# Optimization experiments

Measured on AMD Instinct MI355X. Metric: run time of the kernel, lower is better.

## Reference

```python
import jax
import jax.numpy as jnp
from jax import lax

D_MODEL = 2048
BATCH = 16
SEQ = 2048
DEPTH = 4

GRID_W = 64
CTX_LEN = 256
N_MIXERS = 2
N_RWKV = (DEPTH + N_MIXERS - 1) // N_MIXERS
N_MLSTM = DEPTH // N_MIXERS
N_DIRS = 2
NORM_EPS = 1e-6

RWKV_HEAD = 64
RWKV_HEADS = D_MODEL // RWKV_HEAD
DECAY_LORA = 96
ICLR_LORA = 96
VRES_LORA = 64
GATE_LORA = 256
RWKV_GN_EPS = RWKV_HEAD * 1e-5

MLSTM_HEADS = 8
MLSTM_DV = D_MODEL // MLSTM_HEADS
MLSTM_DK = MLSTM_DV // 2
MLSTM_QK = MLSTM_HEADS * MLSTM_DK
MLSTM_V = MLSTM_HEADS * MLSTM_DV
MLSTM_PROJ = 2 * MLSTM_QK + 2 * MLSTM_V + N_DIRS * 2 * MLSTM_HEADS
CHUNK = 64
GATE_CAP = 15.0

D_FF = ((8 * D_MODEL + 767) // 768) * 256


def _rmsnorm(x, g):
    x32 = x.astype(jnp.float32)
    y = x32 * lax.rsqrt(jnp.mean(x32 * x32, axis=-1, keepdims=True) + NORM_EPS)
    return (y * g.astype(jnp.float32)).astype(x.dtype)


def _head_layernorm(y, n_heads, eps):
    shp = y.shape
    y32 = y.astype(jnp.float32).reshape(shp[:-1] + (n_heads, shp[-1] // n_heads))
    mu = jnp.mean(y32, axis=-1, keepdims=True)
    var = jnp.mean(jnp.square(y32 - mu), axis=-1, keepdims=True)
    return ((y32 - mu) * lax.rsqrt(var + eps)).reshape(shp)


def _grid_shift(h):
    b, t, d = h.shape
    rows = t // GRID_W
    q = d // 4
    g = h.reshape(b, rows, GRID_W, d)
    left = jnp.pad(g[:, :, :-1, :q], ((0, 0), (0, 0), (1, 0), (0, 0)))
    right = jnp.pad(g[:, :, 1:, q:2 * q], ((0, 0), (0, 0), (0, 1), (0, 0)))
    up = jnp.pad(g[:, :-1, :, 2 * q:3 * q], ((0, 0), (1, 0), (0, 0), (0, 0)))
    down = jnp.pad(g[:, 1:, :, 3 * q:], ((0, 0), (0, 1), (0, 0), (0, 0)))
    return jnp.concatenate([left, right, up, down], axis=-1).reshape(b, t, d)


def _seq_shift(h):
    half = h.shape[-1] // 2
    prev = jnp.pad(h[:, :-1, :half], ((0, 0), (1, 0), (0, 0)))
    nxt = jnp.pad(h[:, 1:, half:], ((0, 0), (0, 1), (0, 0)))
    return jnp.concatenate([prev, nxt], axis=-1)


def _dwconv_grid(u, w, bias):
    b, t, ch = u.shape
    rows = t // GRID_W
    y = lax.conv_general_dilated(u.reshape(b, rows, GRID_W, ch), w[:, :, None, :].astype(u.dtype),
                                 (1, 1), 'SAME', dimension_numbers=('NHWC', 'HWIO', 'NHWC'),
                                 feature_group_count=ch)
    return y.reshape(b, t, ch) + bias


def _dwconv_seq(u, w, bias):
    ch = u.shape[-1]
    y = lax.conv_general_dilated(u, w[:, None, :].astype(u.dtype), (1,), 'SAME',
                                 dimension_numbers=('NWC', 'WIO', 'NWC'), feature_group_count=ch)
    return y + bias


def _to_dirs(c_fwd, x_fwd, c_bwd, x_bwd):
    fwd = jnp.concatenate([c_fwd, x_fwd], axis=1)
    bwd = jnp.concatenate([jnp.flip(c_bwd, 1), jnp.flip(x_bwd, 1)], axis=1)
    return jnp.stack([fwd, bwd], axis=0)


def _from_dirs(y, l):
    yf, yb = y[0], y[1]
    return (yf[:, :l] + jnp.flip(yb[:, :l], 1), yf[:, l:] + jnp.flip(yb[:, l:], 1))


def _swiglu(h, w_in, w_out):
    u = h @ w_in
    return (jax.nn.silu(u[..., :D_FF]) * u[..., D_FF:]) @ w_out


def _rwkv7_scan(r, decay, k, v, z, b):
    nz, nb, tt, nh, n = r.shape
    tfirst = lambda a: jnp.moveaxis(a, 2, 0).astype(jnp.float32)

    def step(s, inp):
        r_t, w_t, k_t, v_t, z_t, b_t = inp
        sz = jnp.einsum('zbhvk,zbhk->zbhv', s, z_t)
        s = s * w_t[..., None, :] + sz[..., :, None] * b_t[..., None, :] + v_t[..., :, None] * k_t[..., None, :]
        return s, jnp.einsum('zbhvk,zbhk->zbhv', s, r_t)

    s0 = jnp.zeros((nz, nb, nh, n, n), jnp.float32)
    _, y = lax.scan(step, s0, (tfirst(r), tfirst(decay), tfirst(k), tfirst(v), tfirst(z), tfirst(b)))
    return jnp.moveaxis(y, 0, 2)


def _rwkv7_project(h, xx, p, v_first):
    xr, xw, xk, xv, xa, xg = [h + xx * p['mu'][n] for n in range(6)]
    r = xr @ p['w_r']
    k = xk @ p['w_k']
    v = xv @ p['w_v']
    if v_first is not None:
        v = v + (v_first - v) * jax.nn.sigmoid(p['v0'] + (xv @ p['v1']) @ p['v2'])
    w_pre = p['w0'][:, None, None, :] + jnp.einsum(
        'zbtr,zrd->zbtd', jnp.tanh(jnp.einsum('btd,zdr->zbtr', xw, p['w1'])), p['w2'])
    decay = jnp.exp(-jnp.exp(-jax.nn.softplus(-w_pre.astype(jnp.float32)) - 0.5))
    a = jax.nn.sigmoid(p['a0'][:, None, None, :] + jnp.einsum(
        'zbtr,zrd->zbtd', jnp.einsum('btd,zdr->zbtr', xa, p['a1']), p['a2']))
    g = jax.nn.sigmoid(xg @ p['g1']) @ p['g2']
    kk = (k * p['k_k']).astype(jnp.float32).reshape(k.shape[:-1] + (RWKV_HEADS, RWKV_HEAD))
    kk = (kk / jnp.maximum(jnp.linalg.norm(kk, axis=-1, keepdims=True), 1e-12)).reshape(k.shape).astype(k.dtype)
    k_mod = k * (1 + (a - 1) * p['k_a'])
    return r, decay, k_mod, v, -kk, kk * a, g


def _rwkv7_mixer(hx, hc, p, v_first, need_ctx):
    nb, t, d = hx.shape
    l = hc.shape[1]
    vf_c, vf_x = (None, None) if v_first is None else v_first
    rx, dx, kx, vx, zx, bx, gx = _rwkv7_project(hx, _grid_shift(hx) - hx, p, vf_x)
    rc, dc, kc, vc, zc, bc, gc = _rwkv7_project(hc, _seq_shift(hc) - hc, p, vf_c)
    heads = lambda a: a.reshape(a.shape[:-1] + (RWKV_HEADS, RWKV_HEAD))
    shared = lambda u_c, u_x: heads(_to_dirs(u_c, u_x, u_c, u_x))
    split = lambda u_c, u_x: heads(_to_dirs(u_c[0], u_x[0], u_c[1], u_x[1]))
    y = _rwkv7_scan(shared(rc, rx), split(dc, dx), split(kc, kx), shared(vc, vx), shared(zc, zx), split(bc, bx))
    y_c, y_x = _from_dirs(y.reshape(N_DIRS, nb, l + t, d), l)

    def readout(y_s, r, k_mod, v, g):
        yn = _head_layernorm(y_s, RWKV_HEADS, RWKV_GN_EPS) * p['ln_w'] + p['ln_b']
        rk = heads(r[None] * k_mod * p['r_k'].reshape(-1)).sum(-1).sum(0)
        bonus = (rk[..., None] * heads(v)).reshape(v.shape)
        return ((yn + bonus) * g).astype(hx.dtype) @ p['w_o']

    out_x = readout(y_x, rx, kx, vx, gx)
    out_c = readout(y_c, rc, kc, vc, gc) if need_ctx else None
    return out_x, out_c, (vc, vx)


def _mlstm_chunkwise(q, k, v, ig, lf):
    nz, nb, tt, nh, dk = q.shape
    dv = v.shape[-1]
    nc = tt // CHUNK

    def chunks(a):
        a = a.astype(jnp.float32).reshape((nz, nb, nc, CHUNK, nh) + a.shape[4:])
        return jnp.swapaxes(jnp.moveaxis(a, 2, 0), 3, 4)

    causal = jnp.tril(jnp.ones((CHUNK, CHUNK), dtype=bool))

    def step(carry, inp):
        c_st, n_st, m_st = carry
        qc, kc, vc, ic, fc = inp
        bcum = jnp.cumsum(fc, axis=-1)
        log_d = jnp.where(causal, bcum[..., :, None] - bcum[..., None, :] + ic[..., None, :], -jnp.inf)
        log_inter = bcum + m_st[..., None]
        m_t = jnp.maximum(log_inter, jnp.max(log_d, axis=-1))
        s = jnp.einsum('zbhtd,zbhjd->zbhtj', qc, kc) * jnp.exp(log_d - m_t[..., None])
        w_inter = jnp.exp(log_inter - m_t)
        num = w_inter[..., None] * jnp.einsum('zbhtd,zbhde->zbhte', qc, c_st) + jnp.einsum('zbhtj,zbhje->zbhte', s, vc)
        den = w_inter * jnp.einsum('zbhtd,zbhd->zbht', qc, n_st) + jnp.sum(s, axis=-1)
        h_out = num / jnp.maximum(jnp.abs(den), jnp.exp(-m_t))[..., None]
        b_end = bcum[..., -1]
        a_j = b_end[..., None] - bcum + ic
        m_new = jnp.maximum(b_end + m_st, jnp.max(a_j, axis=-1))
        wk = jnp.exp(a_j - m_new[..., None])[..., None] * kc
        dec = jnp.exp(b_end + m_st - m_new)
        c_st = dec[..., None, None] * c_st + jnp.einsum('zbhjd,zbhje->zbhde', wk, vc)
        n_st = dec[..., None] * n_st + jnp.sum(wk, axis=-2)
        return (c_st, n_st, m_new), h_out

    init = (jnp.zeros((nz, nb, nh, dk, dv), jnp.float32), jnp.zeros((nz, nb, nh, dk), jnp.float32),
            jnp.zeros((nz, nb, nh), jnp.float32))
    _, hs = lax.scan(step, init, (chunks(q), chunks(k), chunks(v), chunks(ig), chunks(lf)))
    hs = jnp.moveaxis(jnp.swapaxes(hs, 3, 4), 0, 2)
    return hs.reshape(nz, nb, tt, nh, dv).astype(v.dtype)


def _mlstm_mixer(hx, hc, p, need_ctx):
    nb, t, d = hx.shape
    l = hc.shape[1]

    def project(h, conv):
        u = h @ p['w_in']
        qk = jax.nn.silu(conv(u[..., :2 * MLSTM_QK]))
        v = u[..., 2 * MLSTM_QK:2 * MLSTM_QK + MLSTM_V]
        o = u[..., 2 * MLSTM_QK + MLSTM_V:2 * MLSTM_QK + 2 * MLSTM_V]
        gates = u[..., 2 * MLSTM_QK + 2 * MLSTM_V:].reshape(u.shape[:-1] + (N_DIRS, 2, MLSTM_HEADS)) + p['b_gate']
        gates = GATE_CAP * jnp.tanh(gates.astype(jnp.float32) / GATE_CAP)
        q = qk[..., :MLSTM_QK] * (MLSTM_DK ** -0.5)
        k = qk[..., MLSTM_QK:]
        return q, k, v, o, gates[..., 0, :], jax.nn.log_sigmoid(gates[..., 1, :])

    qx, kx, vx, ox, ix, fx = project(hx, lambda a: _dwconv_grid(a, p['conv_w'], p['conv_b']))
    qc, kc, vc, oc, ic, fc = project(hc, lambda a: _dwconv_seq(a, p['conv_w'][1], p['conv_b']))
    hd = lambda a, dh: a.reshape(a.shape[:-1] + (MLSTM_HEADS, dh))
    q = hd(_to_dirs(qc, qx, qc, qx), MLSTM_DK)
    k = hd(_to_dirs(kc, kx, kc, kx), MLSTM_DK)
    v = hd(_to_dirs(vc, vx, vc, vx), MLSTM_DV)
    ig = _to_dirs(ic[:, :, 0], ix[:, :, 0], ic[:, :, 1], ix[:, :, 1])
    lf = _to_dirs(fc[:, :, 0], fx[:, :, 0], fc[:, :, 1], fx[:, :, 1])
    h = _mlstm_chunkwise(q, k, v, ig, lf).reshape(N_DIRS, nb, l + t, MLSTM_V)
    h_c, h_x = _from_dirs(h, l)

    def readout(h_s, o):
        hn = _head_layernorm(h_s, MLSTM_HEADS, NORM_EPS) * p['norm_w']
        return (hn * jax.nn.sigmoid(o.astype(jnp.float32))).astype(hx.dtype) @ p['w_out']

    out_x = readout(h_x, ox)
    out_c = readout(h_c, oc) if need_ctx else None
    return out_x, out_c


def setup_inputs(seed: int = 0) -> dict:
    key = jax.random.key(seed)
    ks = iter(jax.random.split(key, 64))
    d = D_MODEL
    na, nbl = N_RWKV, N_MLSTM
    nrm = lambda shape, scale: jax.random.normal(next(ks), shape, jnp.float32) * scale
# ... rest of the reference not shown
```

## Files before the change

kernel.hip:

```cpp
#include <hip/hip_runtime.h>
#include <cstdio>
#include <cstdint>

#define LAS __attribute__((address_space(3)))
#define GAS __attribute__((address_space(1)))
typedef unsigned short bf16_t;
typedef short bf16x8 __attribute__((ext_vector_type(8)));
typedef short bf16x4 __attribute__((ext_vector_type(4)));
typedef float f32x4 __attribute__((ext_vector_type(4)));
typedef float f32x2 __attribute__((ext_vector_type(2)));
typedef unsigned u32x4 __attribute__((ext_vector_type(4)));
typedef unsigned u32x2 __attribute__((ext_vector_type(2)));
#define LDS_WAIT() asm volatile("s_waitcnt lgkmcnt(0)" ::: "memory")
#define VM_WAIT() asm volatile("s_waitcnt vmcnt(0)" ::: "memory")

constexpr int D = 2048, NB = 16, SEQ = 2048, CTXL = 256, SROW = 2304, T = NB * SROW;
constexpr int NGRP = 2, BG = 8, TG = BG * SROW;
constexpr int DFF = 5632;
constexpr int RH = 32;
constexpr int MH = 8, MDV = 256, MDK = 128, MPROJ = 6176, ULD = 6144;
constexpr int MODLD = 6 * D;
constexpr int NIN = 37;
enum { I_X = 0, I_C, I_CTX, I_CCTX, I_MODW, I_MODB, I_NORMG, I_FINALG, I_MU, I_WR, I_WK, I_WV, I_WO, I_W0, I_W1, I_W2, I_A0, I_A1, I_A2, I_G1, I_G2, I_KK, I_KA, I_RK, I_LNW, I_LNB,
       I_V0, I_V1, I_V2, I_MWIN, I_BGATE, I_CONVW, I_CONVB, I_MNORMW, I_MWOUT, I_FWIN, I_FWOUT };
// ... 500 lines not shown
      build_small(t, (bf16_t*)((char*)wm + WM_V1), 256, D, [=](int n, int k) -> float { return n < 64 ? v1[(size_t)k * 64 + n] : 0.f; }); }
    { const float* w2 = a->in[I_W2] + (size_t)jl * 2 * 96 * D;
      build_small(t, (bf16_t*)((char*)wm + WM_W2), 2 * D, 256, [=](int n, int k) -> float { const int z = n >= D ? 1 : 0, ch = n - z * D, kk = k - 96 * z; return (kk >= 0 && kk < 96) ? w2[((size_t)z * 96 + kk) * D + ch] : 0.f; }); }
    { const float* a2 = a->in[I_A2] + (size_t)jl * 2 * 96 * D;
      build_small(t, (bf16_t*)((char*)wm + WM_A2), 2 * D, 256, [=](int n, int k) -> float { const int z = n >= D ? 1 : 0, ch = n - z * D, kk = k - 96 * z; return (kk >= 0 && kk < 96) ? a2[((size_t)z * 96 + kk) * D + ch] : 0.f; }); }
    { const float* g2 = a->in[I_G2] + (size_t)jl * 256 * D;
      build_small(t, (bf16_t*)((char*)wm + WM_G2), D, 256, [=](int n, int k) -> float { return g2[(size_t)k * D + n]; }); }
    if (jl > 0) { const float* v2 = a->in[I_V2] + (size_t)(jl - 1) * 64 * D;
      build_small(t, (bf16_t*)((char*)wm + WM_V2), D, 256, [=](int n, int k) -> float { return k < 64 ? v2[(size_t)k * D + n] : 0.f; }); }
}
__device__ __forceinline__ void convert_mlstm(const Tc& t, CArgs a, int jl) {
    bf16_t* win = (bf16_t*)(a->ws + WS_WMIX + WM_MIN); bf16_t* wout = (bf16_t*)(a->ws + WS_WMIX + WM_MOUT);
    tr_matrix(t, a->in[I_MWIN] + (size_t)jl * D * MPROJ, D, MPROJ, MPROJ, win, D, RmId());
    { u32x4* z = (u32x4*)(win + (size_t)MPROJ * D); const int total = (6400 - MPROJ) * D / 8; unsigned zz = 0u; asm volatile("" : "+v"(zz)); const u32x4 zero = {zz, zz, zz, zz};
      for (int i = t.gw * 64 + t.lane; i < total; i += t.ngw * 64) z[i] = zero; }
    tr_matrix(t, a->in[I_MWOUT] + (size_t)jl * D * D, D, D, D, wout, D, RmId());
}
__device__ __forceinline__ void convert_ffn_in(const Tc& t, CArgs a, int layer) {
    tr_matrix(t, a->in[I_FWIN] + (size_t)layer * D * 2 * DFF, D, 2 * DFF, 2 * DFF, (bf16_t*)(a->ws + WS_WFFN + WF_IN), D, RmSwiglu());
}
__device__ __forceinline__ void convert_ffn_out(const Tc& t, CArgs a, int layer) {
    tr_matrix(t, a->in[I_FWOUT] + (size_t)layer * DFF * D, DFF, D, D, (bf16_t*)(a->ws + WS_WFFN + WF_OUT), DFF, RmId());
}
__device__ __forceinline__ bool tail_crew(const Tc& t, int urot0, int nwg, Tc& ts) {
    const int G = t.G, r = nwg % G, c = (t.bid + G - (urot0 % G)) % G;
    ts = t;
    if (r == 0) return true;
    if (c < r) return false;
    ts.bid = c - r; ts.G = G - r; ts.gw = ts.bid * 8 + t.wave; ts.ngw = ts.G * 8; return true;
}

__device__ __forceinline__ void ph_prologue(const Tc& t, CArgs a) {
    LAS float* S = (LAS float*)t.lds;
    { f32x4 cv[17];
#pragma unroll
      for (int b = 0; b < 17; ++b) cv[b] = *(const f32x4*)((b < 16 ? a->in[I_C] + (size_t)b * D : a->in[I_CCTX]) + 4 * t.tid);
      const int k = 4 * t.tid;
#pragma unroll
      for (int b = 0; b < 17; ++b) { const f32x4 s = {siluf_(cv[b][0]), siluf_(cv[b][1]), siluf_(cv[b][2]), siluf_(cv[b][3])};
          *(LAS f32x4*)(S + b * 2056 + (k >> 10) * 1028 + (k & 1023)) = s; } }
    __syncthreads();
    float* mod = (float*)(a->ws + WS_MOD);
    const int col = t.lane & 31, kh = t.lane >> 5;
    for (int it = t.wave * t.G + t.bid; it < 4 * 384; it += t.ngw) { const int layer = it / 384, n0 = 32 * (it % 384);
        const auto wrs = __builtin_amdgcn_make_buffer_rsrc((void*)(a->in[I_MODW] + (size_t)layer * D * MODLD), (short)0, (int)((size_t)D * MODLD * 4), 0x00020000);
        const unsigned voff = (unsigned)(kh * 1024 * MODLD + n0 + col) * 4u;
        const LAS float* Sk = S + kh * 1028;
        f32x2 acc[17];
#pragma unroll
        for (int b = 0; b < 17; ++b) acc[b] = (f32x2){0.f, 0.f};
        float wa[8], wb[8];
#define MOD_LD(dst, k0_) do { _Pragma("unroll") for (int j = 0; j < 8; ++j) dst[j] = __builtin_bit_cast(float, __builtin_amdgcn_raw_buffer_load_b32(wrs, voff, (unsigned)(((k0_) + j) * MODLD * 4), 0)); } while (0)
#define MOD_FMA(src, k0_) do { _Pragma("unroll") for (int j4 = 0; j4 < 2; ++j4) { _Pragma("unroll") for (int b = 0; b < 17; ++b) { const f32x4 s = *(const LAS f32x4*)(Sk + b * 2056 + (k0_) + 4 * j4); \
            acc[b] = acc[b] + (f32x2){s[0], s[1]} * (f32x2){src[4 * j4], src[4 * j4 + 1]} + (f32x2){s[2], s[3]} * (f32x2){src[4 * j4 + 2], src[4 * j4 + 3]}; } asm volatile("" ::: "memory"); } } while (0)
        MOD_LD(wa, 0);
#pragma unroll 1
        for (int k0 = 0; k0 < 1024; k0 += 16) {
            MOD_LD(wb, k0 + 8);
            MOD_FMA(wa, k0);
            if (k0 + 16 < 1024) MOD_LD(wa, k0 + 16);
            MOD_FMA(wb, k0 + 8); }
#undef MOD_LD
#undef MOD_FMA
#pragma unroll
        for (int b = 0; b < 17; ++b) { float v = acc[b].x + acc[b].y; v += shfl_xor_(v, 32, t.lane);
            if (kh == 0) mod[((size_t)layer * 17 + b) * MODLD + n0 + col] = v + a->in[I_MODB][layer * MODLD + n0 + col]; } }
    __syncthreads();
}

template <bool OUT_BF16>
__device__ __forceinline__ void norm_rows(const Tc& t, CArgs a, int layer, int which, int row_begin, int nrows, void* out, bool from_inputs = false) {
    const float* xres = (const float*)(a->ws + WS_XRES);
    const float* mod = (const float*)(a->ws + WS_MOD) + (size_t)layer * 17 * MODLD;
    const int npw = (nrows + t.ngw - 1) / t.ngw;
    f32x4 gg[8], gm[8], sh[8];
    { const f32x4* gp = (const f32x4*)(a->in[I_NORMG] + (size_t)(layer * 2 + which) * D) + t.lane;
#pragma unroll
      for (int j = 0; j < 8; ++j) gg[j] = gp[64 * j]; }
    int cur_idx = -1;
    auto rowptr = [&](int r) -> const f32x4* { const int grow = row_begin + r; const int gb = grow / SROW, gs = grow % SROW;
        const float* rp = from_inputs ? (gs < CTXL ? a->in[I_CTX] + ((size_t)gb * CTXL + gs) * D : a->in[I_X] + ((size_t)gb * SEQ + (gs - CTXL)) * D) : xres + (size_t)grow * D;
        return (const f32x4*)rp + t.lane; };
    const int rfirst = t.gw * npw;
    if (rfirst >= nrows) return;
    const int nmine = (nrows - rfirst) < npw ? (nrows - rfirst) : npw;
    f32x4 xn[8];
    { const f32x4* xr = rowptr(rfirst);
#pragma unroll
      for (int j = 0; j < 8; ++j) xn[j] = xr[64 * j]; }
    for (int i = 0; i < nmine; ++i) { const int r = rfirst + i; const int grow = row_begin + r; const int idx = (grow % SROW) < CTXL ? 16 : grow / SROW;
        f32x4 v[8];
#pragma unroll
        for (int j = 0; j < 8; ++j) v[j] = xn[j];
        if (idx != cur_idx) { cur_idx = idx;
            const f32x4* shp = (const f32x4*)(mod + (size_t)idx * MODLD + (3 * which) * D) + t.lane; const f32x4* scp = (const f32x4*)(mod + (size_t)idx * MODLD + (3 * which + 1) * D) + t.lane;
#pragma unroll
            for (int j = 0; j < 8; ++j) { sh[j] = shp[64 * j]; gm[j] = gg[j] * (scp[64 * j] + 1.0f); } }
        if (i + 1 < nmine) { const f32x4* xr = rowptr(r + 1);
#pragma unroll
            for (int j = 0; j < 8; ++j) xn[j] = xr[64 * j]; }
        asm volatile("" ::: "memory");
        float ss = 0.f;
#pragma unroll
        for (int j = 0; j < 8; ++j) ss += (v[j].x * v[j].x + v[j].y * v[j].y) + (v[j].z * v[j].z + v[j].w * v[j].w);
        const float rstd = rsqrtf(wave_sum_dpp(ss) * (1.0f / D) + 1e-6f);
#pragma unroll
        for (int j = 0; j < 8; ++j) { const f32x4 o = v[j] * rstd * gm[j] + sh[j];
            if (OUT_BF16) { u32x2 w; w.x = pk2(o.x, o.y); w.y = pk2(o.z, o.w); ((u32x2*)((bf16_t*)out + (size_t)r * D))[64 * j + t.lane] = w; }
            else ((f32x4*)((float*)out + (size_t)r * D))[64 * j + t.lane] = o; }
        asm volatile("" ::: "memory");
    }
}

__device__ __forceinline__ void r2_mix(const Tc& t, CArgs a, int jl) {
    const bf16_t* H = (const bf16_t*)(a->ws + WS_ACT + AR_H);
    const int sl = t.gw & 3, c0 = 512 * sl + 8 * t.lane;
    const float* mu = a->in[I_MU] + (size_t)jl * 6 * D + c0;
    f32x4 m0[6], m1[6];
#pragma unroll
    for (int m = 0; m < 6; ++m) { m0[m] = *(const f32x4*)(mu + m * D); m1[m] = *(const f32x4*)(mu + m * D + 4); }
    const int rstep = t.ngw >> 2;
    for (int r0 = t.gw >> 2; r0 < TG; r0 += 4 * rstep) {
        u32x4 hw[4], nw[4];
#pragma unroll
        for (int k = 0; k < 4; ++k) { const int r = r0 + k * rstep; hw[k] = (u32x4){0u, 0u, 0u, 0u}; nw[k] = hw[k];
            if (r < TG) { const int s = r % SROW; int nr;
                if (s < CTXL) nr = sl < 2 ? (s > 0 ? r - 1 : -1) : (s < CTXL - 1 ? r + 1 : -1);
                else { const int i = s - CTXL, gr = i >> 6, gc = i & 63; nr = sl == 0 ? (gc > 0 ? r - 1 : -1) : sl == 1 ? (gc < 63 ? r + 1 : -1) : sl == 2 ? (gr > 0 ? r - 64 : -1) : (gr < 31 ? r + 64 : -1); }
                hw[k] = *(const u32x4*)(H + (size_t)r * D + c0);
                if (nr >= 0) nw[k] = *(const u32x4*)(H + (size_t)nr * D + c0); } }
        asm volatile("" ::: "memory");
#pragma unroll
        for (int k = 0; k < 4; ++k) { const int r = r0 + k * rstep;
            if (r < TG) {
                const f32x4 h0 = {lo_bf(hw[k].x), hi_bf(hw[k].x), lo_bf(hw[k].y), hi_bf(hw[k].y)}, h1 = {lo_bf(hw[k].z), hi_bf(hw[k].z), lo_bf(hw[k].w), hi_bf(hw[k].w)};
                const f32x4 n0 = {lo_bf(nw[k].x), hi_bf(nw[k].x), lo_bf(nw[k].y), hi_bf(nw[k].y)}, n1 = {lo_bf(nw[k].z), hi_bf(nw[k].z), lo_bf(nw[k].w), hi_bf(nw[k].w)};
                const f32x4 x0 = n0 - h0, x1 = n1 - h1;
#pragma unroll
                for (int m = 0; m < 6; ++m) { const f32x4 o0 = h0 + x0 * m0[m], o1 = h1 + x1 * m1[m];
                    u32x4 w; w.x = pk2(o0.x, o0.y); w.y = pk2(o0.z, o0.w); w.z = pk2(o1.x, o1.y); w.w = pk2(o1.z, o1.w);
                    *(u32x4*)(a->ws + WS_ACT + AR_MIX + (size_t)m * SLOT + ((size_t)r * D + c0) * 2) = w; } } }
        asm volatile("" ::: "memory");
    }
}

constexpr int R5_L = 16;
constexpr int R5_ZR = 0, R5_BK = 4608, R5_BKT = 9216, R5_V = 14336, R5_GL = 18432, R5_CH = 18688;
constexpr int R5_BUF = 2 * R5_CH;
constexpr int R5_GR = 2 * R5_BUF;
constexpr int R5_GRCH = 3072;
constexpr int R5_DS = R5_GR + 2 * R5_GRCH;
constexpr int R5_YS = R5_DS + 8 * 1024;
constexpr int R5_PW = R5_YS + 2 * 2 * 4096;
constexpr int R5_END = R5_PW + 4 * 4096;
static_assert(R5_END <= LDSCTL_OFF, "scan LDS");
__device__ __forceinline__ int r5_seq(int z, int tt) { return z == 0 ? tt : (tt < CTXL ? CTXL - 1 - tt : SROW + CTXL - 1 - tt); }

__device__ __forceinline__ void r5_scan(const Tc& t, CArgs a, int jl, int layer, int g) {
    const bf16_t* R = (const bf16_t*)(a->ws + WS_ACT + AR_R);
    const bf16_t* Kb = (const bf16_t*)(a->ws + WS_ACT + AR_K);
    const bf16_t* Vb = (layer == 0) ? (const bf16_t*)(a->ws + WS_VF) + (size_t)g * TG * D : (const bf16_t*)(a->ws + WS_ACT + AR_V);
    const int w = t.wave, lane = t.lane, c2 = w >> 2, q = w & 3, l15 = lane & 15, q4 = lane >> 4;
    for (int pair = t.bid; pair < BG * RH; pair += t.G) {
        const int z = pair / (BG * RH / 2), bl = (pair / (RH / 2)) % BG, h = 2 * (pair % (RH / 2)) + c2;
        const bf16_t* E = (const bf16_t*)(a->ws + WS_ACT + AR_MIX + (size_t)z * SLOT);
        const bf16_t* Aa = (const bf16_t*)(a->ws + WS_ACT + AR_MIX + (size_t)(2 + z) * SLOT);
        bf16_t* Y = (bf16_t*)(a->ws + WS_ACT + AR_Y + (size_t)z * SLOT);
        float* RKo = (float*)(a->ws + WS_ACT + AR_RK) + (size_t)z * TG * 32;
        const size_t colb = (size_t)h * 64 + lane;
        f32x4 ST[4];
#pragma unroll
        for (int cb = 0; cb < 4; ++cb) ST[cb] = (f32x4){0.f, 0.f, 0.f, 0.f};
        const int pst = q == 0 ? 0 : 6 * (q - 1), npass = q == 0 ? 0 : (q == 3 ? 2 : 3);
        const int hf = lane >> 5, pi = lane & 31;
        unsigned ce[8], pr[3], pk[3], pv[3], pa[3];
        const int sd = z == 0 ? 1 : -1;
        const bf16_t* Eh = E + (size_t)bl * SROW * D + (size_t)h * 64; const bf16_t* Rh = R + (size_t)bl * SROW * D + (size_t)h * 64; const bf16_t* Kh = Kb + (size_t)bl * SROW * D + (size_t)h * 64;
        const bf16_t* Vh = Vb + (size_t)bl * SROW * D + (size_t)h * 64; const bf16_t* Ah = Aa + (size_t)bl * SROW * D + (size_t)h * 64;
        f32x2 kkc2, kac2, rkc2;
        { const size_t c0 = (size_t)jl * D + (size_t)h * 64 + 2 * pi; kkc2 = *(const f32x2*)(a->in[I_KK] + c0); kac2 = *(const f32x2*)(a->in[I_KA] + c0); rkc2 = *(const f32x2*)(a->in[I_RK] + c0); }
        auto prep_load = [&](int n) {
            if (q == 0) return;
            const int s0 = r5_seq(z, n * R5_L); const unsigned rlo = (unsigned)(sd > 0 ? s0 : s0 - 15) * (unsigned)D;
#pragma unroll
            for (int ps = 0; ps < 3; ++ps) if (ps < npass) { const int st = pst + 2 * ps + hf; const unsigned off = rlo + (unsigned)((sd > 0 ? st : 15 - st) * D) + 2u * (unsigned)pi;
                pr[ps] = *(const unsigned*)(Rh + off); pk[ps] = *(const unsigned*)(Kh + off); pv[ps] = *(const unsigned*)(Vh + off); pa[ps] = *(const unsigned*)(Ah + off); }
        };
        auto halfsum = [&](float v) -> float { v = sum16_(v); const float h0 = rl_(v, 0) + rl_(v, 16), h1 = rl_(v, 32) + rl_(v, 48); return hf ? h1 : h0; };
        auto prep_finish = [&](int n) {
            if (q == 0) return;
            LAS unsigned char* cbuf = t.lds + (n & 1) * R5_BUF + c2 * R5_CH;
            LAS bf16_t* ZR = (LAS bf16_t*)(cbuf + R5_ZR); LAS bf16_t* BK = (LAS bf16_t*)(cbuf + R5_BK); LAS bf16_t* BKT = (LAS bf16_t*)(cbuf + R5_BKT);
            LAS float* Vs = (LAS float*)(cbuf + R5_V); LAS float* GL = (LAS float*)(cbuf + R5_GL);
            const LAS f32x2* PW = (const LAS f32x2*)(t.lds + R5_PW + ((n & 1) * 2 + c2) * 4096);
            if (q == 3 && hf == 0) { const f32x2 lg = PW[15 * 32 + pi]; *(LAS f32x2*)(GL + 2 * pi) = (f32x2){__expf(lg.x), __expf(lg.y)}; }
            const int s0 = r5_seq(z, n * R5_L); float rkv[3] = {0.f, 0.f, 0.f};
#pragma unroll
            for (int ps = 0; ps < 3; ++ps) if (ps < npass) { const int st = pst + 2 * ps + hf;
                const f32x2 lgs = PW[st * 32 + pi]; f32x2 lgp = {0.f, 0.f}; if (st > 0) lgp = PW[(st - 1) * 32 + pi];
                const f32x2 r2 = {lo_bf(pr[ps]), hi_bf(pr[ps])}, k2 = {lo_bf(pk[ps]), hi_bf(pk[ps])}, v2 = {lo_bf(pv[ps]), hi_bf(pv[ps])}, a2 = {lo_bf(pa[ps]), hi_bf(pa[ps])};
                f32x2 kk2 = k2 * kkc2; const float n2 = halfsum(kk2.x * kk2.x + kk2.y * kk2.y); kk2 = kk2 * __builtin_amdgcn_rsqf(fmaxf(n2, 1e-24f));
                const f32x2 km2 = k2 * ((a2 - 1.0f) * kac2 + 1.0f);
                const f32x2 rkm = r2 * km2 * rkc2; const float rk = halfsum(rkm.x + rkm.y);
                rkv[ps] = rk;
                const f32x2 gi = {__expf(-lgs.x), __expf(-lgs.y)}, gt = {__expf(lgs.x), __expf(lgs.y)}, gp = {__expf(lgp.x), __expf(lgp.y)};
                const f32x2 zt = kk2 * gp * -1.0f, rt = r2 * gt, bt = kk2 * a2 * gi, kt = km2 * gi;
                const unsigned zw = pk2(zt.x, zt.y), rw = pk2(rt.x, rt.y), bw = pk2(bt.x, bt.y), kw = pk2(kt.x, kt.y);
                *(LAS unsigned*)(ZR + st * 72 + 2 * pi) = zw; *(LAS unsigned*)(ZR + (16 + st) * 72 + 2 * pi) = rw; *(LAS unsigned*)(BK + st * 72 + 2 * pi) = bw; *(LAS unsigned*)(BK + (16 + st) * 72 + 2 * pi) = kw;
                BKT[(2 * pi) * 40 + st] = (bf16_t)(bw & 0xffffu); BKT[(2 * pi + 1) * 40 + st] = (bf16_t)(bw >> 16);
                BKT[(2 * pi) * 40 + 16 + st] = (bf16_t)(kw & 0xffffu); BKT[(2 * pi + 1) * 40 + 16 + st] = (bf16_t)(kw >> 16);
                *(LAS f32x2*)(Vs + st * 64 + 2 * pi) = v2; }
            if (pi == 0) {
#pragma unroll
                for (int ps = 0; ps < 3; ++ps) if (ps < npass) RKo[((size_t)bl * SROW + s0 + sd * (pst + 2 * ps + hf)) * 32 + h] = rkv[ps]; }
        };
        auto cum_load = [&](int m) {
            const int s0 = r5_seq(z, m * R5_L); const unsigned rlo = (unsigned)(sd > 0 ? s0 : s0 - 15) * (unsigned)D;
#pragma unroll
            for (int j = 0; j < 8; ++j) { const int i = 8 * hf + j; ce[j] = *(const unsigned*)(Eh + rlo + (unsigned)((sd > 0 ? i : 15 - i) * D) + 2u * (unsigned)pi); }
        };
        auto cum_finish = [&](int m) {
            LAS f32x2* PW = (LAS f32x2*)(t.lds + R5_PW + ((m & 1) * 2 + c2) * 4096);
            f32x2 cs[8]; f32x2 lg = {0.f, 0.f};
#pragma unroll
            for (int j = 0; j < 8; ++j) { lg = lg + (f32x2){lo_bf(ce[j]), hi_bf(ce[j])}; cs[j] = lg; }
            if (hf == 0) {
#pragma unroll
                for (int j = 0; j < 8; ++j) PW[j * 32 + pi] = cs[j]; }
            asm volatile("s_waitcnt lgkmcnt(0)" ::: "memory");
            const f32x2 base = PW[7 * 32 + pi];
            if (hf == 1) {
#pragma unroll
                for (int j = 0; j < 8; ++j) PW[(8 + j) * 32 + pi] = cs[j] + base; }
        };
        constexpr int NCH = SROW / R5_L;
        if (q == 0) { cum_load(0); cum_finish(0); cum_load(1); cum_finish(1); cum_load(2); } else prep_load(0);
        __syncthreads();
        prep_finish(0); prep_load(1);
        __syncthreads();
        for (int n = 0; n < NCH; ++n) {
            LAS unsigned char* cbuf = t.lds + (n & 1) * R5_BUF + c2 * R5_CH;
            const LAS bf16_t* ZR = (const LAS bf16_t*)(cbuf + R5_ZR); const LAS bf16_t* BK = (const LAS bf16_t*)(cbuf + R5_BK); const LAS bf16_t* BKT = (const LAS bf16_t*)(cbuf + R5_BKT);
            const LAS float* Vs = (const LAS float*)(cbuf + R5_V); const LAS float* GL = (const LAS float*)(cbuf + R5_GL);
            LAS float* Nm = (LAS float*)(t.lds + R5_GR + c2 * R5_GRCH); LAS bf16_t* MKZ = (LAS bf16_t*)(t.lds + R5_GR + c2 * R5_GRCH + 1024); LAS bf16_t* MBK = (LAS bf16_t*)(t.lds + R5_GR + c2 * R5_GRCH + 1536);
            LAS bf16_t* MT = (LAS bf16_t*)(t.lds + R5_GR + c2 * R5_GRCH + 2560);
            { f32x4 gacc = (f32x4){0.f, 0.f, 0.f, 0.f};
#pragma unroll
              for (int ks = 0; ks < 2; ++ks) { const bf16x8 av = *(const LAS bf16x8*)(ZR + ((q & 2) ? 16 + l15 : l15) * 72 + 32 * ks + 8 * q4);
                  const bf16x8 bv = *(const LAS bf16x8*)(BK + ((q & 1) ? 16 + l15 : l15) * 72 + 32 * ks + 8 * q4);
                  gacc = __builtin_amdgcn_mfma_f32_16x16x32_bf16(av, bv, gacc, 0, 0, 0); }
#pragma unroll
              for (int i = 0; i < 4; ++i) { const int tt = 4 * q4 + i, j = l15; const bool keep = (q & 2) ? (j <= tt) : (j < tt); const float val = keep ? gacc[i] : 0.f;
                  if (q == 0) Nm[tt * 16 + j] = val; else if (q == 1) MKZ[tt * 16 + j] = (bf16_t)f2bf(val); else MBK[tt * 32 + (q == 3 ? 16 : 0) + j] = (bf16_t)f2bf(val); }
              if (q == 0) {
                  asm volatile("s_waitcnt lgkmcnt(0)" ::: "memory");
                  LAS float* DS = (LAS float*)(t.lds + R5_DS + w * 1024);
                  float x[4];
#pragma unroll
                  for (int i = 0; i < 4; ++i) x[i] = (4 * q4 + i == l15) ? 1.0f : 0.0f;
#pragma unroll
                  for (int bs = 0; bs < 4; ++bs) {
                      f32x4 nb[4];
#pragma unroll
                      for (int i = 0; i < 4; ++i) nb[i] = *(const LAS f32x4*)(Nm + (4 * q4 + i) * 16 + 4 * bs);
                      if (q4 == bs) { x[1] += nb[1][0] * x[0]; x[2] += nb[2][0] * x[0] + nb[2][1] * x[1]; x[3] += nb[3][0] * x[0] + nb[3][1] * x[1] + nb[3][2] * x[2];
#pragma unroll
                          for (int i = 0; i < 4; ++i) DS[(4 * bs + i) * 16 + l15] = x[i]; }
                      asm volatile("s_waitcnt lgkmcnt(0)" ::: "memory");
                      if (bs < 3 && q4 > bs) { float dj[4];
#pragma unroll
                          for (int j = 0; j < 4; ++j) dj[j] = DS[(4 * bs + j) * 16 + l15];
#pragma unroll
                          for (int i = 0; i < 4; ++i) x[i] += (nb[i][0] * dj[0] + nb[i][1] * dj[1]) + (nb[i][2] * dj[2] + nb[i][3] * dj[3]); }
                      asm volatile("" ::: "memory"); }
#pragma unroll
                  for (int i = 0; i < 4; ++i) MT[(4 * q4 + i) * 16 + l15] = (bf16_t)f2bf(x[i]); } }
            if (n + 1 < NCH) prep_finish(n + 1);
            if (n + 2 < NCH) prep_load(n + 2);
            if (q == 0) {
                if (n + 2 < NCH) cum_finish(n + 2);
                if (n + 3 < NCH) cum_load(n + 3);
                if (n > 0) { const LAS float* ys = (const LAS float*)(t.lds + R5_YS + ((n - 1) & 1) * 8192 + c2 * 4096);
#pragma unroll
                    for (int tt = 0; tt < 16; ++tt) Y[((size_t)bl * SROW + r5_seq(z, (n - 1) * R5_L) + sd * tt) * D + colb] = (bf16_t)f2bf(ys[tt * 64 + lane]); } }
            __syncthreads();
            {
              f32x4 Pz = (f32x4){0.f, 0.f, 0.f, 0.f}, Pr = Pz;
#pragma unroll
              for (int ks = 0; ks < 2; ++ks) { const f32x4 s0 = ST[2 * ks], s1 = ST[2 * ks + 1];
                  u32x4 p; p.x = pk2(s0[0], s0[1]); p.y = pk2(s0[2], s0[3]); p.z = pk2(s1[0], s1[1]); p.w = pk2(s1[2], s1[3]);
                  const bf16x8 bop = __builtin_bit_cast(bf16x8, p);
                  const LAS bf16_t* zr = ZR + l15 * 72 + 32 * ks + 4 * q4; const LAS bf16_t* rr = ZR + (16 + l15) * 72 + 32 * ks + 4 * q4;
                  const u32x2 z0 = *(const LAS u32x2*)zr, z1 = *(const LAS u32x2*)(zr + 16), r0 = *(const LAS u32x2*)rr, r1 = *(const LAS u32x2*)(rr + 16);
                  Pz = __builtin_amdgcn_mfma_f32_16x16x32_bf16(__builtin_bit_cast(bf16x8, (u32x4){z0.x, z0.y, z1.x, z1.y}), bop, Pz, 0, 0, 0);
                  Pr = __builtin_amdgcn_mfma_f32_16x16x32_bf16(__builtin_bit_cast(bf16x8, (u32x4){r0.x, r0.y, r1.x, r1.y}), bop, Pr, 0, 0, 0); }
              float vd[4];
#pragma unroll
              for (int i = 0; i < 4; ++i) vd[i] = Vs[(4 * q4 + i) * 64 + 16 * q + l15];
              const unsigned vp0 = pk2(vd[0], vd[1]), vp1 = pk2(vd[2], vd[3]);
              { const u32x2 m = *(const LAS u32x2*)(MKZ + l15 * 16 + 4 * q4);
                Pz = __builtin_amdgcn_mfma_f32_16x16x32_bf16(__builtin_bit_cast(bf16x8, (u32x4){m.x, m.y, 0u, 0u}), __builtin_bit_cast(bf16x8, (u32x4){vp0, vp1, 0u, 0u}), Pz, 0, 0, 0); }
              { float x[4];
                { const u32x2 mt = *(const LAS u32x2*)(MT + l15 * 16 + 4 * q4);
                  const f32x4 dv = __builtin_amdgcn_mfma_f32_16x16x32_bf16(__builtin_bit_cast(bf16x8, (u32x4){mt.x, mt.y, 0u, 0u}), __builtin_bit_cast(bf16x8, (u32x4){pk2(Pz[0], Pz[1]), pk2(Pz[2], Pz[3]), 0u, 0u}), (f32x4){0.f, 0.f, 0.f, 0.f}, 0, 0, 0);
                  x[0] = dv[0]; x[1] = dv[1]; x[2] = dv[2]; x[3] = dv[3]; }
                const unsigned dp0 = pk2(x[0], x[1]), dp1 = pk2(x[2], x[3]);
                const bf16x8 bdv = __builtin_bit_cast(bf16x8, (u32x4){dp0, dp1, vp0, vp1});
                { const u32x2 m0 = *(const LAS u32x2*)(MBK + l15 * 32 + 4 * q4), m1 = *(const LAS u32x2*)(MBK + l15 * 32 + 16 + 4 * q4);
                  Pr = __builtin_amdgcn_mfma_f32_16x16x32_bf16(__builtin_bit_cast(bf16x8, (u32x4){m0.x, m0.y, m1.x, m1.y}), bdv, Pr, 0, 0, 0); }
                { LAS float* ys = (LAS float*)(t.lds + R5_YS + (n & 1) * 8192 + c2 * 4096);
#pragma unroll
                  for (int i = 0; i < 4; ++i) ys[(4 * q4 + i) * 64 + 16 * q + l15] = Pr[i]; }
#pragma unroll
                for (int cb = 0; cb < 4; ++cb) { const LAS bf16_t* bt = BKT + (16 * cb + l15) * 40 + 4 * q4;
                    const u32x2 b0 = *(const LAS u32x2*)bt, k0 = *(const LAS u32x2*)(bt + 16);
                    ST[cb] = __builtin_amdgcn_mfma_f32_16x16x32_bf16(__builtin_bit_cast(bf16x8, (u32x4){b0.x, b0.y, k0.x, k0.y}), bdv, ST[cb], 0, 0, 0);
                    const f32x4 gl = *(const LAS f32x4*)(GL + 16 * cb + 4 * q4);
                    ST[cb] = ST[cb] * gl; } } }
            __syncthreads();
        }
        if (q == 0) { const LAS float* ys = (const LAS float*)(t.lds + R5_YS + ((NCH - 1) & 1) * 8192 + c2 * 4096);
#pragma unroll
          for (int tt = 0; tt < 16; ++tt) Y[((size_t)bl * SROW + r5_seq(z, (NCH - 1) * R5_L) + sd * tt) * D + colb] = (bf16_t)f2bf(ys[tt * 64 + lane]); }
        __syncthreads();
    }
}
__device__ __forceinline__ void r6_readout(const Tc& t, CArgs a, int jl, int layer, int g) {
    const bf16_t* Y0 = (const bf16_t*)(a->ws + WS_ACT + AR_Y), *Y1 = (const bf16_t*)(a->ws + WS_ACT + AR_Y + SLOT);
    const float* RK0 = (const float*)(a->ws + WS_ACT + AR_RK), *RK1 = RK0 + (size_t)TG * 32;
    const bf16_t* Vb = (layer == 0) ? (const bf16_t*)(a->ws + WS_VF) + (size_t)g * TG * D : (const bf16_t*)(a->ws + WS_ACT + AR_V);
    const bf16_t* Gb = (const bf16_t*)(a->ws + WS_ACT + AR_MIX + 4 * SLOT);
    bf16_t* Ao = (bf16_t*)(a->ws + WS_ACT + AR_AO) + (size_t)g * TG * D;
    const int sl = t.gw & 3, c0 = 512 * sl + 8 * t.lane, head = c0 >> 6;
    const float* lnw = a->in[I_LNW] + (size_t)jl * D + c0, *lnb = a->in[I_LNB] + (size_t)jl * D + c0;
    const f32x4 lw0 = *(const f32x4*)lnw, lw1 = *(const f32x4*)(lnw + 4), lb0 = *(const f32x4*)lnb, lb1 = *(const f32x4*)(lnb + 4);
    const float lw[8] = {lw0.x, lw0.y, lw0.z, lw0.w, lw1.x, lw1.y, lw1.z, lw1.w}, lb[8] = {lb0.x, lb0.y, lb0.z, lb0.w, lb1.x, lb1.y, lb1.z, lb1.w};
    const int rstep = t.ngw >> 2;
    for (int r0 = t.gw >> 2; r0 < TG; r0 += 2 * rstep) {
        u32x4 y0[2], y1[2], vv[2], gg[2]; float rk[2];
#pragma unroll
        for (int k = 0; k < 2; ++k) { const int r = r0 + k * rstep < TG ? r0 + k * rstep : r0; const size_t off = (size_t)r * D + c0;
            y0[k] = *(const u32x4*)(Y0 + off); y1[k] = *(const u32x4*)(Y1 + off); vv[k] = *(const u32x4*)(Vb + off); gg[k] = *(const u32x4*)(Gb + off);
            rk[k] = RK0[(size_t)r * 32 + head] + RK1[(size_t)r * 32 + head]; }
        asm volatile("" ::: "memory");
#pragma unroll
        for (int k = 0; k < 2; ++k) { const int r = r0 + k * rstep; if (r >= TG) break; const size_t off = (size_t)r * D + c0;
            const unsigned a0[4] = {y0[k].x, y0[k].y, y0[k].z, y0[k].w}, a1[4] = {y1[k].x, y1[k].y, y1[k].z, y1[k].w};
            const unsigned av[4] = {vv[k].x, vv[k].y, vv[k].z, vv[k].w}, ag[4] = {gg[k].x, gg[k].y, gg[k].z, gg[k].w};
            float y[8]; float s = 0.f;
#pragma unroll
            for (int i = 0; i < 4; ++i) { y[2 * i] = lo_bf(a0[i]) + lo_bf(a1[i]); y[2 * i + 1] = hi_bf(a0[i]) + hi_bf(a1[i]); s += y[2 * i] + y[2 * i + 1]; }
            s = sum8_(s);
            const float mean = s * (1.0f / 64.0f);
            float qq = 0.f;
#pragma unroll
            for (int i = 0; i < 8; ++i) { y[i] -= mean; qq += y[i] * y[i]; }
            qq = sum8_(qq);
            const float rstd = rsqrtf(qq * (1.0f / 64.0f) + 64e-5f);
            float o[8];
#pragma unroll
            for (int i = 0; i < 4; ++i) { o[2 * i] = (y[2 * i] * rstd * lw[2 * i] + lb[2 * i] + rk[k] * lo_bf(av[i])) * lo_bf(ag[i]);
                o[2 * i + 1] = (y[2 * i + 1] * rstd * lw[2 * i + 1] + lb[2 * i + 1] + rk[k] * hi_bf(av[i])) * hi_bf(ag[i]); }
            u32x4 w; w.x = pk2(o[0], o[1]); w.y = pk2(o[2], o[3]); w.z = pk2(o[4], o[5]); w.w = pk2(o[6], o[7]);
            *(u32x4*)(Ao + off) = w; }
        asm volatile("" ::: "memory");
    }
}

__device__ __forceinline__ void m3_conv(const Tc& t, CArgs a, int jl) {
    const bf16_t* U = (const bf16_t*)(a->ws + WS_ACT + AM_U);
    bf16_t* QK = (bf16_t*)(a->ws + WS_ACT + AM_QK);
    const int sl = t.gw & 7, c0 = 256 * sl + 4 * t.lane;
    const float* cw = a->in[I_CONVW] + (size_t)jl * 9 * D + c0;
    f32x4 wt[9];
#pragma unroll
    for (int k = 0; k < 9; ++k) wt[k] = *(const f32x4*)(cw + k * D);
    const f32x4 bias = *(const f32x4*)(a->in[I_CONVB] + (size_t)jl * D + c0);
    const float sc = c0 < 1024 ? 0.08838834764831845f : 1.0f;
    for (int row = t.gw >> 3; row < T; row += t.ngw >> 3) { const int s = row % SROW;
        f32x4 acc = bias;
        if (s < CTXL) {
#pragma unroll
            for (int dc = -1; dc <= 1; ++dc) if (s + dc >= 0 && s + dc < CTXL) { const u32x2 u = *(const u32x2*)(U + (size_t)(row + dc) * ULD + c0); const f32x4 w = wt[3 + dc + 1];
                acc.x += lo_bf(u.x) * w.x; acc.y += hi_bf(u.x) * w.y; acc.z += lo_bf(u.y) * w.z; acc.w += hi_bf(u.y) * w.w; }
        } else { const int i = s - CTXL, gr = i >> 6, gc = i & 63;
            u32x2 u[9];
#pragma unroll
            for (int dr = -1; dr <= 1; ++dr)
#pragma unroll
                for (int dc = -1; dc <= 1; ++dc) { const bool ok = (gr + dr >= 0) && (gr + dr < 32) && (gc + dc >= 0) && (gc + dc < 64);
                    u[(dr + 1) * 3 + dc + 1] = ok ? *(const u32x2*)(U + (size_t)(row + dr * 64 + dc) * ULD + c0) : (u32x2){0u, 0u}; }
#pragma unroll
            for (int k = 0; k < 9; ++k) { acc.x += lo_bf(u[k].x) * wt[k].x; acc.y += hi_bf(u[k].x) * wt[k].y; acc.z += lo_bf(u[k].y) * wt[k].z; acc.w += hi_bf(u[k].y) * wt[k].w; }
        }
        u32x2 w; w.x = pk2(siluf_(acc.x) * sc, siluf_(acc.y) * sc); w.y = pk2(siluf_(acc.z) * sc, siluf_(acc.w) * sc);
        *(u32x2*)(QK + (size_t)row * D + c0) = w;
    }
}

template <int CTRL> __device__ __forceinline__ float dppz_(float v) { return __int_as_float(__builtin_amdgcn_update_dpp(0, __float_as_int(v), CTRL, 0xF, 0xF, false)); }
template <int CTRL> __device__ __forceinline__ float dppm_(float v) { return __int_as_float(__builtin_amdgcn_update_dpp((int)0xff800000u, __float_as_int(v), CTRL, 0xF, 0xF, false)); }
constexpr int M4_QS = 136, M4_TS = 72;
constexpr int M4_SQ = 0, M4_SK = 17408, M4_SVT = 34816, M4_SWKT = 71680, M4_SP = 90112, M4_F = 99328;
__device__ __forceinline__ void m4_scan(const Tc& t, CArgs a) {
    LAS bf16_t* sQ = (LAS bf16_t*)(t.lds + M4_SQ); LAS bf16_t* sK = (LAS bf16_t*)(t.lds + M4_SK); LAS bf16_t* sVT = (LAS bf16_t*)(t.lds + M4_SVT);
    LAS bf16_t* sWKT = (LAS bf16_t*)(t.lds + M4_SWKT); LAS bf16_t* sP = (LAS bf16_t*)(t.lds + M4_SP);
    LAS float* fI = (LAS float*)(t.lds + M4_F);
    LAS float* fF = fI + 64;
    LAS float* fU = fI + 128;
    LAS float* fG = fI + 192;
    LAS float* fWI = fI + 256;
    LAS float* fEN = fI + 320;
    LAS float* fWS = fI + 384;
    LAS float* fRS = fI + 448;
    LAS float* fQN = fI + 576;
    LAS float* fN = fI + 640;
    LAS float* fSC = fI + 768;
    LAS float* fNP = fI + 832;
    const bf16_t* QK = (const bf16_t*)(a->ws + WS_ACT + AM_QK);
    const bf16_t* U = (const bf16_t*)(a->ws + WS_ACT + AM_U);
    const float* Gt = (const float*)(a->ws + WS_ACT + AM_G);
    const int tid = t.tid, lane = t.lane, w = t.wave, l15 = lane & 15, q4 = lane >> 4;
    for (int chain = t.bid; chain < 2 * NB * MH; chain += t.G) {
        const int z = chain / (NB * MH), b = (chain / MH) % NB, h = chain % MH;
        bf16_t* HZ = (bf16_t*)(a->ws + WS_ACT + (z == 0 ? AM_HB : AM_HZ1));
        f32x4 Cacc[8][2];
#pragma unroll
        for (int db = 0; db < 8; ++db)
#pragma unroll
            for (int e = 0; e < 2; ++e) Cacc[db][e] = (f32x4){0.f, 0.f, 0.f, 0.f};
        float m_old = 0.f;
        if (tid < 128) fN[tid] = 0.f;
        __syncthreads();
        const size_t rowb = (size_t)b * SROW; const int sdir = z == 0 ? 1 : -1;
        u32x4 pq[2], pkk[2], pvv[4]; float pgi = 0.f, pgf = 0.f;
#define M4_LOAD(chn) do { const int t0_ = (chn) * 64; const int sb_ = z == 0 ? t0_ : (t0_ < CTXL ? CTXL - 1 - t0_ : SROW + CTXL - 1 - t0_); \
            _Pragma("unroll") for (int rep = 0; rep < 2; ++rep) { const int cid = tid + 512 * rep, i = cid >> 4, cc = cid & 15; const size_t row = rowb + sb_ + sdir * i; \
                pq[rep] = *(const u32x4*)(QK + row * D + h * MDK + 8 * cc); pkk[rep] = *(const u32x4*)(QK + row * D + 1024 + h * MDK + 8 * cc); } \
            _Pragma("unroll") for (int rep = 0; rep < 4; ++rep) { const int cid = tid + 512 * rep, i = cid & 63, cc = cid >> 6; const size_t row = rowb + sb_ + sdir * i; \
                pvv[rep] = *(const u32x4*)(U + row * ULD + 2048 + h * MDV + 8 * cc); } \
            if (tid < 64) { const size_t row = rowb + sb_ + sdir * tid; pgi = Gt[row * 32 + z * 16 + h]; pgf = Gt[row * 32 + z * 16 + 8 + h]; } } while (0)
        M4_LOAD(0);
        for (int ch = 0; ch < SROW / 64; ++ch) {
            const int t0 = ch * 64;
            const int sbase = z == 0 ? t0 : (t0 < CTXL ? CTXL - 1 - t0 : SROW + CTXL - 1 - t0);
#pragma unroll
            for (int rep = 0; rep < 2; ++rep) { const int cid = tid + 512 * rep, i = cid >> 4, cc = cid & 15;
                *(LAS u32x4*)(sQ + i * M4_QS + 8 * cc) = pq[rep]; *(LAS u32x4*)(sK + i * M4_QS + 8 * cc) = pkk[rep]; }
#pragma unroll
            for (int rep = 0; rep < 4; ++rep) { const int cid = tid + 512 * rep, i = cid & 63, cc = cid >> 6;
                const unsigned wv[4] = {pvv[rep].x, pvv[rep].y, pvv[rep].z, pvv[rep].w};
#pragma unroll
                for (int jj = 0; jj < 4; ++jj) { sVT[(8 * cc + 2 * jj) * M4_TS + i] = (bf16_t)(wv[jj] & 0xffffu); sVT[(8 * cc + 2 * jj + 1) * M4_TS + i] = (bf16_t)(wv[jj] >> 16); } }
            if (ch > 0 && tid < 128) fN[tid] = fSC[0] * fN[tid] + ((fNP[tid] + fNP[128 + tid]) + (fNP[256 + tid] + fNP[384 + tid]));
            if (tid < 64) { fI[tid] = pgi; fF[tid] = pgf; }
            if (ch + 1 < SROW / 64) M4_LOAD(ch + 1);
            __syncthreads();
            if (w == 0) {
                const float ig = fI[lane], lf = fF[lane];
                float bc = lf;
                bc += dppz_<0x111>(bc); bc += dppz_<0x112>(bc); bc += dppz_<0x114>(bc); bc += dppz_<0x118>(bc);
                { const float t0 = rl_(bc, 15), t1 = rl_(bc, 31), t2 = rl_(bc, 47); bc += (lane >= 16 ? t0 : 0.f) + (lane >= 32 ? t1 : 0.f) + (lane >= 48 ? t2 : 0.f); }
                const float g = ig - bc;
                float pm = g;
                pm = fmaxf(pm, dppm_<0x111>(pm)); pm = fmaxf(pm, dppm_<0x112>(pm)); pm = fmaxf(pm, dppm_<0x114>(pm)); pm = fmaxf(pm, dppm_<0x118>(pm));
                { const float t0 = rl_(pm, 15), t1 = rl_(pm, 31), t2 = rl_(pm, 47); const float ninf = -__builtin_inff();
                  pm = fmaxf(pm, fmaxf(fmaxf(lane >= 16 ? t0 : ninf, lane >= 32 ? t1 : ninf), lane >= 48 ? t2 : ninf)); }
                const float b_end = rl_(bc, 63), pm_all = rl_(pm, 63);
                const float m_new = fmaxf(b_end + m_old, b_end + pm_all);
                const float mx = fmaxf(m_old, pm);
                fU[lane] = -mx; fG[lane] = g; fWI[lane] = __expf(m_old - mx); fEN[lane] = __expf(-mx - bc); fWS[lane] = __expf(b_end + g - m_new);
                if (lane == 0) { fSC[0] = __expf(b_end + m_old - m_new); fSC[1] = m_new; }
            }
            const int tb = w >> 1, jb0 = 2 * (w & 1);
// ... 281 lines not shown
```

Before: 18.18 ms.

## Precompute exp gates in cumsum stage and rebalance scan wave roles

The cumulative log-decay stage now stores exp(c) and exp(-c) directly into doubled LDS buffers, so the prep waves read ready gate factors instead of recomputing three exps per element. The cumsum combine uses a small half-base buffer rather than writing all partial sums first. The Y output stores move from wave q==0 to wave q==3 to balance per-wave work, and the Nm triangular-solve loads are hoisted ahead of the dependent loop. This uses more LDS for the scan and puts more exp work on the single cumsum wave.

```diff
diff --git a/kernel.hip b/kernel.hip
--- a/kernel.hip
+++ b/kernel.hip
@@ -676,7 +676,7 @@
 constexpr int R5_DS = R5_GR + 2 * R5_GRCH;
 constexpr int R5_YS = R5_DS + 8 * 1024;
 constexpr int R5_PW = R5_YS + 2 * 2 * 4096;
-constexpr int R5_END = R5_PW + 4 * 4096;
+constexpr int R5_END = R5_PW + 4 * 8192 + 512;
 static_assert(R5_END <= LDSCTL_OFF, "scan LDS");
 __device__ __forceinline__ int r5_seq(int z, int tt) { return z == 0 ? tt : (tt < CTXL ? CTXL - 1 - tt : SROW + CTXL - 1 - tt); }
 
@@ -716,18 +716,18 @@
             LAS unsigned char* cbuf = t.lds + (n & 1) * R5_BUF + c2 * R5_CH;
             LAS bf16_t* ZR = (LAS bf16_t*)(cbuf + R5_ZR); LAS bf16_t* BK = (LAS bf16_t*)(cbuf + R5_BK); LAS bf16_t* BKT = (LAS bf16_t*)(cbuf + R5_BKT);
             LAS float* Vs = (LAS float*)(cbuf + R5_V); LAS float* GL = (LAS float*)(cbuf + R5_GL);
-            const LAS f32x2* PW = (const LAS f32x2*)(t.lds + R5_PW + ((n & 1) * 2 + c2) * 4096);
-            if (q == 3 && hf == 0) { const f32x2 lg = PW[15 * 32 + pi]; *(LAS f32x2*)(GL + 2 * pi) = (f32x2){__expf(lg.x), __expf(lg.y)}; }
+            const LAS f32x2* GT = (const LAS f32x2*)(t.lds + R5_PW + ((n & 1) * 2 + c2) * 8192);
+            const LAS f32x2* GI = GT + 512;
+            if (q == 3 && hf == 0) *(LAS f32x2*)(GL + 2 * pi) = GT[15 * 32 + pi];
             const int s0 = r5_seq(z, n * R5_L); float rkv[3] = {0.f, 0.f, 0.f};
 #pragma unroll
             for (int ps = 0; ps < 3; ++ps) if (ps < npass) { const int st = pst + 2 * ps + hf;
-                const f32x2 lgs = PW[st * 32 + pi]; f32x2 lgp = {0.f, 0.f}; if (st > 0) lgp = PW[(st - 1) * 32 + pi];
+                const f32x2 gt = GT[st * 32 + pi], gi = GI[st * 32 + pi]; f32x2 gp = {1.f, 1.f}; if (st > 0) gp = GT[(st - 1) * 32 + pi];
                 const f32x2 r2 = {lo_bf(pr[ps]), hi_bf(pr[ps])}, k2 = {lo_bf(pk[ps]), hi_bf(pk[ps])}, v2 = {lo_bf(pv[ps]), hi_bf(pv[ps])}, a2 = {lo_bf(pa[ps]), hi_bf(pa[ps])};
                 f32x2 kk2 = k2 * kkc2; const float n2 = halfsum(kk2.x * kk2.x + kk2.y * kk2.y); kk2 = kk2 * __builtin_amdgcn_rsqf(fmaxf(n2, 1e-24f));
                 const f32x2 km2 = k2 * ((a2 - 1.0f) * kac2 + 1.0f);
                 const f32x2 rkm = r2 * km2 * rkc2; const float rk = halfsum(rkm.x + rkm.y);
                 rkv[ps] = rk;
-                const f32x2 gi = {__expf(-lgs.x), __expf(-lgs.y)}, gt = {__expf(lgs.x), __expf(lgs.y)}, gp = {__expf(lgp.x), __expf(lgp.y)};
                 const f32x2 zt = kk2 * gp * -1.0f, rt = r2 * gt, bt = kk2 * a2 * gi, kt = km2 * gi;
                 const unsigned zw = pk2(zt.x, zt.y), rw = pk2(rt.x, rt.y), bw = pk2(bt.x, bt.y), kw = pk2(kt.x, kt.y);
                 *(LAS unsigned*)(ZR + st * 72 + 2 * pi) = zw; *(LAS unsigned*)(ZR + (16 + st) * 72 + 2 * pi) = rw; *(LAS unsigned*)(BK + st * 72 + 2 * pi) = bw; *(LAS unsigned*)(BK + (16 + st) * 72 + 2 * pi) = kw;
@@ -744,18 +744,17 @@
             for (int j = 0; j < 8; ++j) { const int i = 8 * hf + j; ce[j] = *(const unsigned*)(Eh + rlo + (unsigned)((sd > 0 ? i : 15 - i) * D) + 2u * (unsigned)pi); }
         };
         auto cum_finish = [&](int m) {
-            LAS f32x2* PW = (LAS f32x2*)(t.lds + R5_PW + ((m & 1) * 2 + c2) * 4096);
+            LAS f32x2* GT = (LAS f32x2*)(t.lds + R5_PW + ((m & 1) * 2 + c2) * 8192); LAS f32x2* GI = GT + 512;
+            LAS f32x2* HB = (LAS f32x2*)(t.lds + R5_PW + 4 * 8192 + c2 * 256);
             f32x2 cs[8]; f32x2 lg = {0.f, 0.f};
 #pragma unroll
             for (int j = 0; j < 8; ++j) { lg = lg + (f32x2){lo_bf(ce[j]), hi_bf(ce[j])}; cs[j] = lg; }
-            if (hf == 0) {
-#pragma unroll
-                for (int j = 0; j < 8; ++j) PW[j * 32 + pi] = cs[j]; }
+            if (hf == 0) HB[pi] = lg;
             asm volatile("s_waitcnt lgkmcnt(0)" ::: "memory");
-            const f32x2 base = PW[7 * 32 + pi];
-            if (hf == 1) {
-#pragma unroll
-                for (int j = 0; j < 8; ++j) PW[(8 + j) * 32 + pi] = cs[j] + base; }
+            f32x2 base = HB[pi]; if (hf == 0) base = (f32x2){0.f, 0.f};
+#pragma unroll
+            for (int j = 0; j < 8; ++j) { const f32x2 c = cs[j] + base;
+                GT[(8 * hf + j) * 32 + pi] = (f32x2){__expf(c.x), __expf(c.y)}; GI[(8 * hf + j) * 32 + pi] = (f32x2){__expf(-c.x), __expf(-c.y)}; }
         };
         constexpr int NCH = SROW / R5_L;
         if (q == 0) { cum_load(0); cum_finish(0); cum_load(1); cum_finish(1); cum_load(2); } else prep_load(0);
@@ -782,11 +781,16 @@
                   float x[4];
 #pragma unroll
                   for (int i = 0; i < 4; ++i) x[i] = (4 * q4 + i == l15) ? 1.0f : 0.0f;
+                  f32x4 nall[4][4];
+#pragma unroll
+                  for (int bs = 0; bs < 4; ++bs)
+#pragma unroll
+                      for (int i = 0; i < 4; ++i) nall[bs][i] = *(const LAS f32x4*)(Nm + (4 * q4 + i) * 16 + 4 * bs);
 #pragma unroll
                   for (int bs = 0; bs < 4; ++bs) {
                       f32x4 nb[4];
 #pragma unroll
-                      for (int i = 0; i < 4; ++i) nb[i] = *(const LAS f32x4*)(Nm + (4 * q4 + i) * 16 + 4 * bs);
+                      for (int i = 0; i < 4; ++i) nb[i] = nall[bs][i];
                       if (q4 == bs) { x[1] += nb[1][0] * x[0]; x[2] += nb[2][0] * x[0] + nb[2][1] * x[1]; x[3] += nb[3][0] * x[0] + nb[3][1] * x[1] + nb[3][2] * x[2];
 #pragma unroll
                           for (int i = 0; i < 4; ++i) DS[(4 * bs + i) * 16 + l15] = x[i]; }
@@ -803,7 +807,8 @@
             if (n + 2 < NCH) prep_load(n + 2);
             if (q == 0) {
                 if (n + 2 < NCH) cum_finish(n + 2);
-                if (n + 3 < NCH) cum_load(n + 3);
+                if (n + 3 < NCH) cum_load(n + 3); }
+            if (q == 3) {
                 if (n > 0) { const LAS float* ys = (const LAS float*)(t.lds + R5_YS + ((n - 1) & 1) * 8192 + c2 * 4096);
 #pragma unroll
                     for (int tt = 0; tt < 16; ++tt) Y[((size_t)bl * SROW + r5_seq(z, (n - 1) * R5_L) + sd * tt) * D + colb] = (bf16_t)f2bf(ys[tt * 64 + lane]); } }
@@ -843,7 +848,7 @@
                     ST[cb] = ST[cb] * gl; } } }
             __syncthreads();
         }
-        if (q == 0) { const LAS float* ys = (const LAS float*)(t.lds + R5_YS + ((NCH - 1) & 1) * 8192 + c2 * 4096);
+        if (q == 3) { const LAS float* ys = (const LAS float*)(t.lds + R5_YS + ((NCH - 1) & 1) * 8192 + c2 * 4096);
 #pragma unroll
           for (int tt = 0; tt < 16; ++tt) Y[((size_t)bl * SROW + r5_seq(z, (NCH - 1) * R5_L) + sd * tt) * D + colb] = (bf16_t)f2bf(ys[tt * 64 + lane]); }
         __syncthreads();
```

After: 18.17 ms. No clear change (-0.1%).
